# Optimization experiments

Measured on AMD Instinct MI355X. Metric: run time of the kernel, lower is better.

## Reference

```python
"""Hybrid decoder block: adaLN-conditioned macaron SwiGLU FFNs around a parallel, gate-merged pair of token mixers (chunkwise multi-scale retention and differential attention with ALiBi), followed by a final RMSNorm.

Inputs:  x (BATCH, SEQ, D_MODEL) float32, c (BATCH, D_MODEL) float32 conditioning vector, plus per-layer parameters stacked on a leading DEPTH axis.
Output:  (BATCH, SEQ, D_MODEL).
"""
import math
import jax, jax.numpy as jnp
from jax import lax

D_MODEL = 1024
BATCH = 8
SEQ = 2048
DEPTH = 1

RET_HEADS = 4
RET_QK_DIM = D_MODEL // RET_HEADS
RET_V_DIM = 2 * RET_QK_DIM
RET_CHUNK = 128
DIFF_HEAD_DIM = 64
DIFF_HEADS = D_MODEL // (2 * DIFF_HEAD_DIM)
DIFF_V_DIM = 2 * DIFF_HEAD_DIM
Q_BLOCK = 128
D_FF = 2816
N_BRANCH = 2
N_SUB = 3
N_MOD = 3
EPS = 1e-6

RET_QK_W = RET_HEADS * RET_QK_DIM
RET_V_W = RET_HEADS * RET_V_DIM
DIFF_QK_W = DIFF_HEADS * 2 * DIFF_HEAD_DIM
DIFF_V_W = DIFF_HEADS * DIFF_V_DIM
GATE_W = N_BRANCH * D_MODEL
IN_W = 2 * RET_QK_W + 2 * RET_V_W + 2 * DIFF_QK_W + DIFF_V_W + GATE_W
SPLIT_POINTS = (
    RET_QK_W,
    2 * RET_QK_W,
    2 * RET_QK_W + RET_V_W,
    2 * RET_QK_W + 2 * RET_V_W,
    2 * RET_QK_W + 2 * RET_V_W + DIFF_QK_W,
    2 * RET_QK_W + 2 * RET_V_W + 2 * DIFF_QK_W,
    2 * RET_QK_W + 2 * RET_V_W + 2 * DIFF_QK_W + DIFF_V_W,
)


def lambda_init(layer_idx):
    return 0.8 - 0.6 * math.exp(-0.3 * layer_idx)


def rmsnorm(x, g):
    xf = x.astype(jnp.float32)
    y = xf * lax.rsqrt(jnp.mean(xf * xf, axis=-1, keepdims=True) + EPS)
    return (y * g.astype(jnp.float32)).astype(x.dtype)


def modulate(x, g, shift, scale):
    return rmsnorm(x, g) * (1 + scale[:, None, :]) + shift[:, None, :]


def swiglu(h, w_in, w_out):
    a, b = jnp.split(h @ w_in, 2, axis=-1)
    return (jax.nn.silu(a) * b) @ w_out


def retention_chunkwise(q, k, v):
    """Causal multi-scale retention, chunkwise-recurrent form.
    q, k: (B, S, H, dk); v: (B, S, H, dv), float32. Returns (B, S, H, dv)."""
    B, S, H, dk = q.shape
    dv = v.shape[-1]
    C = RET_CHUNK
    N = S // C
    log_g = jnp.log1p(-jnp.exp2(-5.0 - jnp.arange(H, dtype=jnp.float32)))
    pos = jnp.arange(C, dtype=jnp.float32)
    rel = pos[:, None] - pos[None, :]
    decay_intra = jnp.where(rel[None] >= 0,
                            jnp.exp(jnp.maximum(rel, 0.0)[None] * log_g[:, None, None]),
                            0.0)
    xi = jnp.exp((pos + 1.0)[None, :] * log_g[:, None])[..., None]
    zeta = jnp.exp((C - 1.0 - pos)[None, :] * log_g[:, None])[..., None]
    g_chunk = jnp.exp(C * log_g)[:, None, None]

    def to_chunks(t):
        return t.reshape(B, N, C, H, t.shape[-1]).transpose(1, 0, 3, 2, 4)

    def step(R, inp):
        qc, kc, vc = inp
        intra = jnp.einsum('bhcd,bhsd->bhcs', qc, kc) * decay_intra
        o = (jnp.einsum('bhcs,bhse->bhce', intra, vc)
             + jnp.einsum('bhcd,bhde->bhce', qc, R) * xi)
        R = R * g_chunk + jnp.einsum('bhsd,bhse->bhde', kc * zeta, vc)
        return R, o

    R0 = jnp.zeros((B, H, dk, dv), jnp.float32)
    _, o = lax.scan(step, R0, (to_chunks(q), to_chunks(k), to_chunks(v)))
    return o.transpose(1, 0, 3, 2, 4).reshape(B, S, H, dv)


def diff_attention(q, k, v, lam):
    """Causal differential attention with ALiBi, swept over 128-query blocks.
    q, k: (B, H, 2, S, dh) float32; v: (B, H, S, dv) float32. Returns (B, S, H, dv)."""
    B, H, _, S, dh = q.shape
    dv = v.shape[-1]
    nb = S // Q_BLOCK
    scale = dh ** -0.5
    slopes = jnp.exp2(-8.0 * (jnp.arange(H, dtype=jnp.float32) + 1.0) / H)
    kpos = jnp.arange(S)

    def block(i):
        start = i * Q_BLOCK
        qb = lax.dynamic_slice_in_dim(q, start, Q_BLOCK, axis=3)
        qpos = start + jnp.arange(Q_BLOCK)
        dist = (qpos[:, None] - kpos[None, :]).astype(jnp.float32)
        bias = -slopes[:, None, None] * dist
        s = jnp.einsum('bhmqd,bhmkd->bhmqk', qb, k) * scale + bias[None, :, None]
        s = jnp.where(dist >= 0, s, -jnp.inf)
        p = jax.nn.softmax(s, axis=-1)
        a = p[:, :, 0] - lam * p[:, :, 1]
        return jnp.einsum('bhqk,bhkd->bhqd', a, v)

    o = lax.map(block, jnp.arange(nb))
    return o.transpose(1, 0, 3, 2, 4).reshape(B, S, H, dv)


def setup_inputs(seed: int = 0) -> dict:
    key = jax.random.key(seed)
    ks = jax.random.split(key, 18)
    L, D, F = DEPTH, D_MODEL, D_FF
    nrm = lambda k, shape, fan_in: jax.random.normal(k, shape, jnp.float32) * fan_in ** -0.5
    return {
        "x": jax.random.normal(ks[0], (BATCH, SEQ, D), jnp.float32),
        "c": jax.random.normal(ks[1], (BATCH, D), jnp.float32),
        "w_cond": nrm(ks[2], (L, D, N_SUB * N_MOD * D), D),
        "b_cond": 0.01 * jax.random.normal(ks[3], (L, N_SUB * N_MOD * D), jnp.float32),
        "g_norm": 1.0 + 0.02 * jax.random.normal(ks[4], (L, N_SUB, D), jnp.float32),
        "w_ffn1_in": nrm(ks[5], (L, D, 2 * F), D),
        "w_ffn1_out": nrm(ks[6], (L, F, D), F),
        "w_in": nrm(ks[7], (L, D, IN_W), D),
        "w_ret_out": nrm(ks[8], (L, RET_V_W, D), RET_V_W),
        "diff_lambda": 0.1 * jax.random.normal(ks[9], (L, 4, DIFF_HEAD_DIM), jnp.float32),
        "diff_subln": 1.0 + 0.02 * jax.random.normal(ks[10], (L, DIFF_V_DIM), jnp.float32),
        "w_diff_out": nrm(ks[11], (L, DIFF_V_W, D), DIFF_V_W),
        "w_out": nrm(ks[12], (L, D, D), D),
        "w_ffn2_in": nrm(ks[13], (L, D, 2 * F), D),
        "w_ffn2_out": nrm(ks[14], (L, F, D), F),
        "g_final": 1.0 + 0.02 * jax.random.normal(ks[15], (D,), jnp.float32),
    }


def reference(x, c, w_cond, b_cond, g_norm, w_ffn1_in, w_ffn1_out, w_in, w_ret_out,
              diff_lambda, diff_subln, w_diff_out, w_out, w_ffn2_in, w_ffn2_out, g_final):
    B, S, D = x.shape
    c_act = jax.nn.silu(c)
    for l in range(DEPTH):
        mod = (c_act @ w_cond[l] + b_cond[l]).reshape(B, N_SUB, N_MOD, D)

        h = modulate(x, g_norm[l, 0], mod[:, 0, 0], mod[:, 0, 1])
        x = x + 0.5 * mod[:, 0, 2][:, None, :] * swiglu(h, w_ffn1_in[l], w_ffn1_out[l])

        h = modulate(x, g_norm[l, 1], mod[:, 1, 0], mod[:, 1, 1])
        rq, rk, rv, rg, dq, dk_, dv_, gates = jnp.split(h @ w_in[l], SPLIT_POINTS, axis=-1)

        f32 = jnp.float32
        rq = rq.reshape(B, S, RET_HEADS, RET_QK_DIM).astype(f32)
        rk = rk.reshape(B, S, RET_HEADS, RET_QK_DIM).astype(f32) * RET_QK_DIM ** -0.5
        rv = rv.reshape(B, S, RET_HEADS, RET_V_DIM).astype(f32)
        ro = retention_chunkwise(rq, rk, rv)
        mu = jnp.mean(ro, axis=-1, keepdims=True)
        var = jnp.mean(jnp.square(ro - mu), axis=-1, keepdims=True)
        ro = ((ro - mu) * lax.rsqrt(var + EPS)).reshape(B, S, RET_V_W).astype(x.dtype)
        y_ret = (jax.nn.silu(rg) * ro) @ w_ret_out[l]

        lam_init = lambda_init(l)
        lp = diff_lambda[l].astype(f32)
        lam = jnp.exp(jnp.sum(lp[0] * lp[1])) - jnp.exp(jnp.sum(lp[2] * lp[3])) + lam_init
        dq = dq.reshape(B, S, DIFF_HEADS, 2, DIFF_HEAD_DIM).transpose(0, 2, 3, 1, 4).astype(f32)
        dk_ = dk_.reshape(B, S, DIFF_HEADS, 2, DIFF_HEAD_DIM).transpose(0, 2, 3, 1, 4).astype(f32)
        dv_ = dv_.reshape(B, S, DIFF_HEADS, DIFF_V_DIM).transpose(0, 2, 1, 3).astype(f32)
        do = diff_attention(dq, dk_, dv_, lam)
        do = rmsnorm(do, diff_subln[l]) * (1.0 - lam_init)
        y_diff = do.reshape(B, S, DIFF_V_W).astype(x.dtype) @ w_diff_out[l]

        gates = jax.nn.sigmoid(gates.reshape(B, S, N_BRANCH, D))
        y = gates[:, :, 0] * y_ret + gates[:, :, 1] * y_diff
        x = x + mod[:, 1, 2][:, None, :] * (y @ w_out[l])

        h = modulate(x, g_norm[l, 2], mod[:, 2, 0], mod[:, 2, 1])
        x = x + 0.5 * mod[:, 2, 2][:, None, :] * swiglu(h, w_ffn2_in[l], w_ffn2_out[l])

    return rmsnorm(x, g_final)
```

## Files before the change

### kernel.hip

```cpp
#include <hip/hip_runtime.h>
#include <hip/hip_cooperative_groups.h>
#include <cstdio>
#include <cstdint>
namespace cg = cooperative_groups;

#define LAS __attribute__((address_space(3)))
#define DI __device__ __forceinline__
typedef unsigned short bf16_t;
typedef short bf16x8 __attribute__((ext_vector_type(8)));
typedef float f32x4 __attribute__((ext_vector_type(4)));
typedef float f32x16 __attribute__((ext_vector_type(16)));
typedef unsigned u32x4 __attribute__((ext_vector_type(4)));
typedef unsigned u32x2 __attribute__((ext_vector_type(2)));
typedef short s16x4 __attribute__((ext_vector_type(4)));

constexpr int D = 1024, SEQ = 2048, NB = 8, M = NB * SEQ, FF = 2816, INW = 11264, NMOD = 9216;
constexpr int GB = 4, MG = GB * SEQ;
constexpr int C_RQ = 0, C_RK = 1024, C_RV = 2048, C_RG = 4096, C_DQ = 6144, C_DK = 7168, C_DV = 8192, C_GT = 9216;
constexpr float EPS = 1e-6f;
constexpr size_t MiB = 1u << 20;
constexpr size_t WS_CTL = 0, WS_BAR = 16384, CTL_ZERO = 65536, WS_MOD = 65536, WS_W1I = 1 * MiB, WS_W1O = 12 * MiB, WS_WIN = 18 * MiB, WS_WRO = 40 * MiB, WS_WDO = 44 * MiB, WS_WO = 46 * MiB,
                 WS_H = 48 * MiB, WS_BIG = 80 * MiB, WS_END = 256 * MiB;
constexpr int LDS_BYTES = 131072 + 256;

DI unsigned cvt_pk_bf16(float lo, float hi) { unsigned r; asm volatile("v_cvt_pk_bf16_f32 %0, %1, %2" : "=v"(r) : "v"(lo), "v"(hi)); return r; }
DI float bf_lo(unsigned w) { return __uint_as_float(w << 16); }
DI float bf_hi(unsigned w) { return __uint_as_float(w & 0xffff0000u); }
DI float sigmoidf_(float x) { return __builtin_amdgcn_rcpf(1.f + __expf(-x)); }
DI float siluf_(float x) { return x * sigmoidf_(x); }
DI unsigned char* opq(unsigned char* p) { asm volatile("" : "+s"(p)); return p; }
DI unsigned opqv(unsigned v) { asm volatile("" : "+v"(v)); return v; }
DI f32x16 zero16() { float z = 0.f; asm volatile("" : "+v"(z)); f32x16 r; _Pragma("unroll") for (int i = 0; i < 16; ++i) r[i] = z; return r; }
DI int opqi(int v) { asm volatile("" : "+s"(v)); return v; }
DI int olane() { int l; asm volatile("v_mbcnt_lo_u32_b32 %0, -1, 0\n\tv_mbcnt_hi_u32_b32 %0, -1, %0" : "=v"(l)); return l; }
DI float wave_sum(float v) {
    const int l = olane();
#pragma unroll
    for (int o = 1; o < 64; o <<= 1) v += __uint_as_float(__builtin_amdgcn_ds_bpermute((l ^ o) << 2, __float_as_uint(v)));
    return v;
}
DI float xhalf_sum(float v) { auto rr = __builtin_amdgcn_permlane32_swap(__float_as_uint(v), __float_as_uint(v), false, false); return __uint_as_float(rr[0]) + __uint_as_float(rr[1]); }
DI float xhalf_max(float v) { auto rr = __builtin_amdgcn_permlane32_swap(__float_as_uint(v), __float_as_uint(v), false, false); return fmaxf(__uint_as_float(rr[0]), __uint_as_float(rr[1])); }

namespace pg8 {
constexpr int BM = 256, BK = 64, HALF = 128, HTB = HALF * BK * 2, STAGE_BYTES = 8 * HTB, NXCD = 8, WGM = 8;
__host__ __device__ __forceinline__ int lds_byte(int r, int c) { const int st = (r >> 4) * 2 + (c >> 5), rr = r & 15, cc = c & 31, ob = rr * 64 + cc * 2; return st * 1024 + (ob ^ (((ob >> 9) & 1) << 5)); }
__host__ __device__ __forceinline__ void stage_rc(int b, int& R, int& C) { const int st = b / 1024, sb = b % 1024, swz = sb ^ (((sb >> 9) & 1) << 5); R = (st >> 1) * 16 + swz / 64; C = (st & 1) * 32 + (swz % 64) / 2; }
__host__ __device__ __forceinline__ int perm32(int rho) { const int n = rho >> 4, i = rho & 15; return 8 * (i >> 2) + 4 * n + (i & 3); }

struct Unit { int pm, pn; };
struct Gemm { const bf16_t* A; const bf16_t* Bt; int M, N, K, lda, ldb; };

struct StaticOrder {
    int nM, nN, nwg, G, c;
    __host__ __device__ void init(int M_, int N_, int G_, int c_) { nM = M_ / BM; nN = N_ / BM; nwg = nM * nN; G = G_; c = c_; }
    __host__ __device__ bool next(int i, Unit& u) const {
        const long L = (long)i * G + c; if (L >= nwg) return false;
        int wgid = (int)L; { const int q = nwg / NXCD, r = nwg % NXCD, xcd = wgid % NXCD, off = wgid / NXCD; wgid = (xcd < r ? xcd * (q + 1) : r * (q + 1) + (xcd - r) * q) + off; }
        const int nig = WGM * nN, gid = wgid / nig, fm = gid * WGM, gsz = (nM - fm) < WGM ? (nM - fm) : WGM;
        u.pm = fm + ((wgid % nig) % gsz); u.pn = (wgid % nig) / gsz; return true;
    }
};


struct EpiSwiglu {
    static constexpr bool PERM = true;
    bf16_t* U; int ldc;
    DI void operator()(const f32x4 (&acc)[2][2][4][2], const Unit& u, int wr, int wc, int fr, int fq) const {
        const int row0 = u.pm * BM + wr * 64 + fr, col0 = u.pn * 128 + wc * 32 + 8 * fq;
#pragma unroll
        for (int ai = 0; ai < 2; ++ai)
#pragma unroll
            for (int m = 0; m < 4; ++m) {
                bf16_t* rowp = U + (size_t)(row0 + ai * HALF + m * 16) * ldc + col0;
                const f32x4 a0 = acc[ai][0][m][0], a1 = acc[ai][0][m][1], b0 = acc[ai][1][m][0], b1 = acc[ai][1][m][1];
                float v[8];
#pragma unroll
                for (int i = 0; i < 4; ++i) { v[i] = siluf_(a0[i]) * b0[i]; v[4 + i] = siluf_(a1[i]) * b1[i]; }
                u32x4 w; w.x = cvt_pk_bf16(v[0], v[1]); w.y = cvt_pk_bf16(v[2], v[3]); w.z = cvt_pk_bf16(v[4], v[5]); w.w = cvt_pk_bf16(v[6], v[7]);
                *(u32x4*)rowp = w;
            }
    }
};
struct EpiResid {
    static constexpr bool PERM = false;
    const float* base; float* out; const float* gate; float coef; int b0;
    DI void operator()(const f32x4 (&acc)[2][2][4][2], const Unit& u, int wr, int wc, int fr, int fq) const {
        const int row0 = u.pm * BM + wr * 64 + fr, col0 = u.pn * BM + wc * 32 + 4 * fq;
        const float* gp = gate + (size_t)(b0 + (u.pm >> 3)) * NMOD + col0;
        f32x4 gv[2][2];
#pragma unroll
        for (int bj = 0; bj < 2; ++bj)
#pragma unroll
            for (int n = 0; n < 2; ++n) gv[bj][n] = *(const f32x4*)(gp + bj * HALF + n * 16) * coef;
#pragma unroll
        for (int ai = 0; ai < 2; ++ai)
#pragma unroll
            for (int m = 0; m < 4; ++m) {
                const size_t off = (size_t)(row0 + ai * HALF + m * 16) * D + col0;
#pragma unroll
                for (int bj = 0; bj < 2; ++bj)
#pragma unroll
                    for (int n = 0; n < 2; ++n) { const f32x4 x = *(const f32x4*)(base + off + bj * HALF + n * 16); *(f32x4*)(out + off + bj * HALF + n * 16) = x + gv[bj][n] * acc[ai][bj][m][n]; }
            }
    }
};
struct EpiProj {
    static constexpr bool PERM = true;
    bf16_t* P;
    DI void operator()(const f32x4 (&acc)[2][2][4][2], const Unit& u, int wr, int wc, int fr, int fq) const {
        const int row0 = u.pm * BM + wr * 64 + fr, col0 = u.pn * BM + wc * 32 + 8 * fq;
        const int t = u.pn >> 2; const int act = (t == 1) ? 1 : ((t == 4 || t == 5) ? 2 : ((t >= 9) ? 3 : ((t == 6) ? 4 : 0)));
        const float lgh = __builtin_amdgcn_logf(1.f - __builtin_amdgcn_exp2f(-5.f - (float)(u.pn & 3)));
#pragma unroll
        for (int ai = 0; ai < 2; ++ai)
#pragma unroll
            for (int m = 0; m < 4; ++m) {
                bf16_t* rowp = P + (size_t)(row0 + ai * HALF + m * 16) * INW + col0;
#pragma unroll
                for (int bj = 0; bj < 2; ++bj) {
                    f32x4 v0 = acc[ai][bj][m][0], v1 = acc[ai][bj][m][1];
                    if (act == 1) { const float f = 0.0625f * __builtin_amdgcn_exp2f(lgh * (float)(31 - ((row0 + m * 16) & 31))); v0 = v0 * f; v1 = v1 * f; }
                    else if (act == 4) { v0 = v0 * 0.18033688011112042f; v1 = v1 * 0.18033688011112042f; }
                    else if (act == 2) {
#pragma unroll
                        for (int i = 0; i < 4; ++i) { v0[i] = siluf_(v0[i]); v1[i] = siluf_(v1[i]); } }
                    else if (act == 3) {
#pragma unroll
                        for (int i = 0; i < 4; ++i) { v0[i] = sigmoidf_(v0[i]); v1[i] = sigmoidf_(v1[i]); } }
                    u32x4 w; w.x = cvt_pk_bf16(v0[0], v0[1]); w.y = cvt_pk_bf16(v0[2], v0[3]); w.z = cvt_pk_bf16(v1[0], v1[1]); w.w = cvt_pk_bf16(v1[2], v1[3]);
                    *(u32x4*)(rowp + bj * HALF) = w;
                }
            }
    }
};
struct EpiY {
    static constexpr bool PERM = true;
    bf16_t* P; int gcol; int add;
    DI void operator()(const f32x4 (&acc)[2][2][4][2], const Unit& u, int wr, int wc, int fr, int fq) const {
        const int row0 = u.pm * BM + wr * 64 + fr, col0 = u.pn * BM + wc * 32 + 8 * fq;
#pragma unroll
        for (int ai = 0; ai < 2; ++ai)
#pragma unroll
            for (int m = 0; m < 4; ++m) {
                bf16_t* rowp = P + (size_t)(row0 + ai * HALF + m * 16) * INW + col0;
#pragma unroll
                for (int bj = 0; bj < 2; ++bj) {
                    const f32x4 v0 = acc[ai][bj][m][0], v1 = acc[ai][bj][m][1];
                    const u32x4 g = *(const u32x4*)(rowp + gcol + bj * HALF);
                    float o[8];
                    o[0] = bf_lo(g.x) * v0[0]; o[1] = bf_hi(g.x) * v0[1]; o[2] = bf_lo(g.y) * v0[2]; o[3] = bf_hi(g.y) * v0[3];
                    o[4] = bf_lo(g.z) * v1[0]; o[5] = bf_hi(g.z) * v1[1]; o[6] = bf_lo(g.w) * v1[2]; o[7] = bf_hi(g.w) * v1[3];
                    if (add) { const u32x4 y = *(const u32x4*)(rowp + bj * HALF);
                        o[0] += bf_lo(y.x); o[1] += bf_hi(y.x); o[2] += bf_lo(y.y); o[3] += bf_hi(y.y); o[4] += bf_lo(y.z); o[5] += bf_hi(y.z); o[6] += bf_lo(y.w); o[7] += bf_hi(y.w); }
                    u32x4 w; w.x = cvt_pk_bf16(o[0], o[1]); w.y = cvt_pk_bf16(o[2], o[3]); w.z = cvt_pk_bf16(o[4], o[5]); w.w = cvt_pk_bf16(o[6], o[7]);
                    *(u32x4*)(rowp + bj * HALF) = w;
                }
            }
    }
};

template <class Epi, class Sched>
DI void gemm_phase(LAS unsigned char* lds, const Gemm g, const Sched& S, const Epi& E, const int wid) {
    const int lane = olane(), tid = wid * 64 + lane, wr = wid >> 2, wc = wid & 3, fr = lane & 15, fq = lane >> 4;
    const int K = g.K, nt = K / BK;
    unsigned voffA[2], voffB[2];
#pragma unroll
    for (int i = 0; i < 2; ++i) { int R, C; stage_rc(tid * 16 + i * 8192, R, C); const int Rb = Epi::PERM ? ((R & ~31) + perm32(R & 31)) : R;
        voffA[i] = (unsigned)(R * g.lda + C) * 2u; voffB[i] = (unsigned)(Rb * g.ldb + C) * 2u; }
    const size_t kstep = (size_t)(BK * 2);
    const size_t hsA = (size_t)HALF * g.lda * 2, hsB = (size_t)HALF * g.ldb * 2;
    const size_t tsA = 2 * hsA, tsB = 2 * hsB;
    const unsigned ldsw = (unsigned)wid * 1024u;
    const int aoff = lds_byte(wr * 64 + fr, fq * 8), boff = lds_byte(wc * 32 + fr, fq * 8);
#define PG8_SA(b, h) (((b) * 2 + (h)) * HTB)
#define PG8_SB(b, h) ((4 + (b) * 2 + (h)) * HTB)
#define PG8_STAGE(bufoff, gbase, voff) do { _Pragma("unroll") for (int _i = 0; _i < 2; ++_i) \
        __builtin_amdgcn_global_load_lds((const unsigned*)((const char*)(gbase) + (voff)[_i]), (LAS unsigned*)(lds + (bufoff) + ldsw + _i * 8192), 16, 0, 0); } while (0)
// ... 91 lines not shown
            const float base = (float)(64 * t + 4 * h - iq) * c2 - mrun;
            f32x16 st[2];
            { float bv = base;
#pragma unroll
              for (int kb = 0; kb < 2; ++kb)
#pragma unroll
                  for (int i = 0; i < 16; ++i) { st[kb][i] = bv; bv += ((i & 3) == 3) ? c2x5 : c2; } }
            { bf16x8 kf[8];
#pragma unroll
              for (int kb = 0; kb < 2; ++kb)
#pragma unroll
                  for (int ks = 0; ks < 4; ++ks) kf[kb * 4 + ks] = *(const LAS bf16x8*)((size_t)(ka ^ (32 * ks)) + kb * 8192);
              __builtin_amdgcn_sched_barrier(0);
#pragma unroll
              for (int ks = 0; ks < 4; ++ks)
#pragma unroll
                  for (int kb = 0; kb < 2; ++kb) st[kb] = MFMA32(kf[kb * 4 + ks], qf[ks], st[kb]); }
            s16x4 vl0[2], vh0[2], vl1[2], vh1[2];
            __builtin_amdgcn_sched_barrier(0);
            DV_LOAD(vl0, vh0, 0);
            __builtin_amdgcn_sched_barrier(0);
            if (DIAG && 64 * t + 63 > q0) {
                const int lim = iq - 64 * t - 4 * h;
#pragma unroll
                for (int kb = 0; kb < 2; ++kb)
#pragma unroll
                    for (int i = 0; i < 16; ++i) if (32 * kb + (i & 3) + 8 * (i >> 2) > lim) st[kb][i] = -INFINITY;
            }
            float mx = fmaxf(st[0][0], st[1][0]);
#pragma unroll
            for (int i = 1; i < 16; ++i) mx = fmaxf(mx, fmaxf(st[0][i], st[1][i]));
            mx = xhalf_max(mx);
            if (DIAG && first) {
                first = false; mrun = mx;
#pragma unroll
                for (int kb = 0; kb < 2; ++kb)
#pragma unroll
                    for (int i = 0; i < 16; ++i) st[kb][i] -= mx;
            } else if (__any(mx > 5.f)) {
                const float dl = fmaxf(mx, 0.f), alpha = __builtin_amdgcn_exp2f(-dl);
                mrun += dl; lrun *= alpha;
#pragma unroll
                for (int kb = 0; kb < 2; ++kb)
#pragma unroll
                    for (int i = 0; i < 16; ++i) st[kb][i] -= dl;
#pragma unroll
                for (int eb = 0; eb < 4; ++eb) o[eb] = o[eb] * alpha;
            }
            float ls = 0.f;
#pragma unroll
            for (int kb = 0; kb < 2; ++kb)
#pragma unroll
                for (int i = 0; i < 16; ++i) { const float p = __builtin_amdgcn_exp2f(st[kb][i]); st[kb][i] = p; ls += p; }
            lrun += ls;
            bf16x8 pf[4];
#pragma unroll
            for (int s = 0; s < 4; ++s) pf[s] = pack8(st[s >> 1], 8 * (s & 1));
            __builtin_amdgcn_sched_barrier(0);
            DV_LOAD(vl1, vh1, 1); __builtin_amdgcn_sched_barrier(0); DV_MMA(vl0, vh0, 0); __builtin_amdgcn_sched_barrier(0);
            DV_LOAD(vl0, vh0, 2); __builtin_amdgcn_sched_barrier(0); DV_MMA(vl1, vh1, 1); __builtin_amdgcn_sched_barrier(0);
            DV_LOAD(vl1, vh1, 3); __builtin_amdgcn_sched_barrier(0); DV_MMA(vl0, vh0, 2); __builtin_amdgcn_sched_barrier(0);
            DV_LOAD(vl0, vh0, 4); __builtin_amdgcn_sched_barrier(0); DV_MMA(vl1, vh1, 3); __builtin_amdgcn_sched_barrier(0);
            DV_LOAD(vl1, vh1, 5); __builtin_amdgcn_sched_barrier(0); DV_MMA(vl0, vh0, 4); __builtin_amdgcn_sched_barrier(0);
            DV_LOAD(vl0, vh0, 6); __builtin_amdgcn_sched_barrier(0); DV_MMA(vl1, vh1, 5); __builtin_amdgcn_sched_barrier(0);
            DV_LOAD(vl1, vh1, 7); __builtin_amdgcn_sched_barrier(0); DV_MMA(vl0, vh0, 6); __builtin_amdgcn_sched_barrier(0);
            DV_MMA(vl1, vh1, 7);
#undef DV_LOAD
#undef DV_MMA
}
DI void diff_unit(LAS unsigned char* lds, bf16_t* P, int b, int head, int qb, const LAS float* lamp, const float* subln, const int wid) {
    const int lane = olane(), r = lane & 31, h = lane >> 5;
    const int mp = wid >> 2, qg = wid & 3, q0 = 128 * qb + 32 * qg, iq = q0 + r;
    bf16_t* rowb = P + (size_t)b * SEQ * INW;
    bf16x8 qf[4];
    { const bf16_t* qp = rowb + (size_t)iq * INW + C_DQ + head * 128 + mp * 64 + 8 * h;
#pragma unroll
      for (int ks = 0; ks < 4; ++ks) qf[ks] = *(const bf16x8*)(qp + 16 * ks); }
    const int NT = 2 * (qb + 1);
    unsigned koff[2], voff[2];
#pragma unroll
    for (int i = 0; i < 2; ++i) { const int L = wid * 2 + i, row = 4 * L + (lane >> 4), p = lane & 15, ch = p ^ fsw(row);
        koff[i] = (unsigned)(row * INW + C_DK + head * 128 + ch * 8) * 2u; voff[i] = (unsigned)(row * INW + C_DV + head * 128 + ch * 8) * 2u; }
    const char* gb = (const char*)rowb;
    const float slope = __builtin_amdgcn_exp2f(-(float)(head + 1));
    const float c2 = slope * 1.4426950408889634f, c2x5 = 5.f * c2;
    const int fr_ = fsw(r);
    const unsigned K0 = 256 * r + 16 * ((8 * mp + h) ^ fr_);
    const int i16 = lane & 15, q4 = i16 >> 2, p4 = i16 & 3, gg = (lane >> 4) & 1;
    int vlow[2], ebx[4];
#pragma unroll
    for (int jh = 0; jh < 2; ++jh) vlow[jh] = 256 * (8 * jh + 4 * h + q4) + 16 * ((2 * gg + (p4 >> 1)) ^ (2 * jh + h)) + 8 * (p4 & 1);
#pragma unroll
    for (int eb = 0; eb < 4; ++eb) ebx[eb] = 64 * (eb ^ q4);
    const unsigned V0a = vlow[0] + 64 * q4, V0b = vlow[1] + 64 * q4;
    f32x16 o[4];
#pragma unroll
    for (int eb = 0; eb < 4; ++eb) o[eb] = zero16();
    float mrun = 0.f, lrun = 0.f; bool first = true;
#define DIFF_DMA(t, bi) do { const char* src_ = gb + (size_t)(t) * 64 * INW * 2; _Pragma("unroll") for (int i_ = 0; i_ < 2; ++i_) { \
        dma16(src_ + koff[i_], lds + (bi) * 32768 + (wid * 2 + i_) * 1024); dma16(src_ + voff[i_], lds + (bi) * 32768 + 16384 + (wid * 2 + i_) * 1024); } } while (0)
    WAITV0();
    DIFF_DMA(NT - 1, 0); DIFF_DMA(NT - 2, 1); if (NT > 2) DIFF_DMA(NT - 3, 2);
    for (int it = 0; it < 2; ++it) {
        const int t = NT - 1 - it;
        if (it + 2 < NT) asm volatile("s_waitcnt vmcnt(8)\n\ts_barrier" ::: "memory");
        else if (it + 1 < NT) asm volatile("s_waitcnt vmcnt(4)\n\ts_barrier" ::: "memory");
        else asm volatile("s_waitcnt vmcnt(0)\n\ts_barrier" ::: "memory");
        if (it + 3 < NT) DIFF_DMA(t - 3, (it + 3) & 3);
        if (64 * t <= q0 + 31) diff_tile<true>(o, mrun, lrun, first, qf, lds, it & 3, K0, V0a, V0b, t, iq, h, q0, c2, c2x5);
    }
    for (int it = 2; it < NT; ++it) {
        const int t = NT - 1 - it;
        if (it + 2 < NT) asm volatile("s_waitcnt vmcnt(8)\n\ts_barrier" ::: "memory");
        else if (it + 1 < NT) asm volatile("s_waitcnt vmcnt(4)\n\ts_barrier" ::: "memory");
        else asm volatile("s_waitcnt vmcnt(0)\n\ts_barrier" ::: "memory");
        if (it + 3 < NT) DIFF_DMA(t - 3, (it + 3) & 3);
        diff_tile<false>(o, mrun, lrun, first, qf, lds, it & 3, K0, V0a, V0b, t, iq, h, q0, c2, c2x5);
    }
#undef DIFF_DMA
    { const float lt = xhalf_sum(lrun), inv = 1.f / lt;
#pragma unroll
      for (int eb = 0; eb < 4; ++eb) o[eb] = o[eb] * inv; }
    __syncthreads();
    LAS float* X = (LAS float*)(lds + qg * 16384);
    const int lane3 = olane();
    if (mp == 1) {
#pragma unroll
        for (int eb = 0; eb < 4; ++eb)
#pragma unroll
            for (int i = 0; i < 16; ++i) X[(eb * 16 + i) * 64 + lane3] = o[eb][i];
    }
    __syncthreads();
    if (mp == 0) {
        const int lane2 = olane(), h2 = lane2 >> 5, iq2 = q0 + (lane2 & 31);
        const float lam = lamp[0];
        float ss = 0.f;
#pragma unroll
        for (int eb = 0; eb < 4; ++eb)
#pragma unroll
            for (int i = 0; i < 16; ++i) { const float d = o[eb][i] - lam * X[(eb * 16 + i) * 64 + lane2]; o[eb][i] = d; ss += d * d; }
        ss = xhalf_sum(ss);
        const float rs = __builtin_amdgcn_rsqf(ss * (1.f / 128.f) + EPS) * 0.8f;
        bf16_t* op = rowb + (size_t)iq2 * INW + C_DQ + head * 128 + 4 * h2;
#pragma unroll
        for (int eb = 0; eb < 4; ++eb)
#pragma unroll
            for (int g4 = 0; g4 < 4; ++g4) { const int e = 32 * eb + 8 * g4; const f32x4 w = *(const f32x4*)(subln + e + 4 * h2);
                u32x2 v; v.x = cvt_pk_bf16(o[eb][4 * g4 + 0] * rs * w[0], o[eb][4 * g4 + 1] * rs * w[1]); v.y = cvt_pk_bf16(o[eb][4 * g4 + 2] * rs * w[2], o[eb][4 * g4 + 3] * rs * w[3]);
                *(u32x2*)(op + e) = v; }
    }
    __syncthreads();
}

template <bool DIAG>
DI void ret_tile(f32x16 (&o)[8], const bf16x8 (&qf)[8], LAS unsigned char* lds, const int bufi, const unsigned K0, const unsigned V0a, const unsigned V0b, LAS float* XS, LAS const float* XP,
                 const int t, const int iq, const int h, const int q0, const float lg) {
#define RV_LOAD(L, Hh, g_) do { _Pragma("unroll") for (int e3 = 0; e3 < 4; ++e3) { L[e3] = vtr((LAS const unsigned char*)(size_t)(va0 ^ (64 * e3)) + 256 * ((g_) & 1) + 16384 * ((g_) >> 1)); Hh[e3] = vtr((LAS const unsigned char*)(size_t)(va1 ^ (64 * e3)) + 256 * ((g_) & 1) + 16384 * ((g_) >> 1)); } } while (0)
#define RV_MMA(L, Hh, g_) do { _Pragma("unroll") for (int e3 = 0; e3 < 4; ++e3) { const bf16x8 vf = __builtin_shufflevector(L[e3], Hh[e3], 0, 1, 2, 3, 4, 5, 6, 7); o[4 * ((g_) & 1) + e3] = MFMA32(vf, pf[(g_) >> 1], o[4 * ((g_) & 1) + e3]); } } while (0)
    const bool live = !DIAG || (32 * t <= q0 + 31);
    const unsigned kbase = (unsigned)(size_t)lds + bufi * 49152;
    const unsigned ka = opqv(kbase + K0), va0 = opqv(kbase + 16384 + V0a), va1 = opqv(kbase + 16384 + V0b);
    f32x16 st = zero16();
    if (live) {
        { bf16x8 kf[8];
#pragma unroll
          for (int ks = 0; ks < 8; ++ks) kf[ks] = *(const LAS bf16x8*)(size_t)(ka ^ (32 * ks));
          __builtin_amdgcn_sched_barrier(0);
#pragma unroll
          for (int ks = 0; ks < 8; ++ks) st = MFMA32(kf[ks], qf[ks], st); }
#pragma unroll
        for (int i = 0; i < 16; ++i) XS[i * 64] = st[i];
    }
    __syncthreads();
    if (live) {
#pragma unroll
        for (int i = 0; i < 16; ++i) st[i] += XP[i * 64];
        const float rowf = __builtin_amdgcn_exp2f(lg * (float)(iq - 32 * t - 31));
#pragma unroll
        for (int i = 0; i < 16; ++i) st[i] *= rowf;
        if (DIAG && 32 * t + 31 > q0) {
            const int lim = iq - 32 * t - 4 * h;
#pragma unroll
            for (int i = 0; i < 16; ++i) if ((i & 3) + 8 * (i >> 2) > lim) st[i] = 0.f;
        }
        bf16x8 pf[2];
        pf[0] = pack8(st, 0); pf[1] = pack8(st, 8);
        s16x4 vl0[4], vh0[4], vl1[4], vh1[4];
        __builtin_amdgcn_sched_barrier(0);
        RV_LOAD(vl0, vh0, 0); __builtin_amdgcn_sched_barrier(0);
        RV_LOAD(vl1, vh1, 1); __builtin_amdgcn_sched_barrier(0); RV_MMA(vl0, vh0, 0); __builtin_amdgcn_sched_barrier(0);
        RV_LOAD(vl0, vh0, 2); __builtin_amdgcn_sched_barrier(0); RV_MMA(vl1, vh1, 1); __builtin_amdgcn_sched_barrier(0);
        RV_LOAD(vl1, vh1, 3); __builtin_amdgcn_sched_barrier(0); RV_MMA(vl0, vh0, 2); __builtin_amdgcn_sched_barrier(0);
        RV_MMA(vl1, vh1, 3);
    }
#undef RV_LOAD
#undef RV_MMA
}
DI void ret_unit(LAS unsigned char* lds, bf16_t* P, int b, int head, int qb, const int wid) {
    const int lane = olane(), r = lane & 31, h = lane >> 5;
    const int hh = wid >> 2, qg = wid & 3, q0 = 128 * qb + 32 * qg, iq = q0 + r;
    bf16_t* rowb = P + (size_t)b * SEQ * INW;
    bf16x8 qf[8];
    { const bf16_t* qp = rowb + (size_t)iq * INW + C_RQ + head * 256 + 128 * hh + 8 * h;
#pragma unroll
      for (int ks = 0; ks < 8; ++ks) qf[ks] = *(const bf16x8*)(qp + 16 * ks); }
    const int NT = 4 * (qb + 1);
    unsigned goff[6];
#pragma unroll
    for (int i = 0; i < 6; ++i) { const int L = wid * 6 + i;
        if (L < 16) { const int row = 2 * L + (lane >> 5), pos = lane & 31, ch = (pos & 16) + ((pos & 15) ^ fsw(row)); goff[i] = (unsigned)(row * INW + C_RK + head * 256 + ch * 8) * 2u; }
        else { const int row = L - 16, ch = (lane & 48) + ((lane & 15) ^ fsw(row)); goff[i] = (unsigned)(row * INW + C_RV + head * 512 + ch * 8) * 2u; } }
    const char* gb = (const char*)rowb;
    const float lg = __builtin_amdgcn_logf(1.f - __builtin_amdgcn_exp2f(-5.f - (float)head));
    const int fr_ = fsw(r);
    const int i16 = lane & 15, q4 = i16 >> 2, p4 = i16 & 3, gg = (lane >> 4) & 1;
    int vlow[2], ebx[4];
#pragma unroll
    for (int jh = 0; jh < 2; ++jh) vlow[jh] = 1024 * (8 * jh + 4 * h + q4) + 16 * ((2 * gg + (p4 >> 1)) ^ (2 * jh + h)) + 8 * (p4 & 1) + 512 * hh;
#pragma unroll
    for (int e3 = 0; e3 < 4; ++e3) ebx[e3] = 64 * (e3 ^ q4);
    const unsigned V0a = vlow[0] + 64 * q4, V0b = vlow[1] + 64 * q4;
    const unsigned K0 = 512 * r + 256 * hh + 16 * (h ^ fr_);
    LAS float* XS = (LAS float*)(lds + 98304 + wid * 4096) + lane;
    LAS const float* XP = (LAS const float*)(lds + 98304 + (wid ^ 4) * 4096) + lane;
    f32x16 o[8];
#pragma unroll
    for (int eb = 0; eb < 8; ++eb) o[eb] = zero16();
#define RET_DMA(t, bi) do { const char* src_ = gb + (size_t)(t) * 32 * INW * 2; _Pragma("unroll") for (int i_ = 0; i_ < 6; ++i_) dma16(src_ + goff[i_], lds + (bi) * 49152 + (wid * 6 + i_) * 1024); } while (0)
    RET_DMA(0, 0);
    for (int t = 0; t < NT; ++t) {
        WAITV0(); __syncthreads();
        if (t + 1 < NT) RET_DMA(t + 1, (t + 1) & 1);
        ret_tile<true>(o, qf, lds, t & 1, K0, V0a, V0b, XS, XP, t, iq, h, q0, lg);
    }
#undef RET_DMA
    float s1 = 0.f, s2 = 0.f;
#pragma unroll
    for (int eb = 0; eb < 8; ++eb)
#pragma unroll
        for (int i = 0; i < 16; ++i) { const float v = o[eb][i]; s1 += v; s2 += v * v; }
    s1 = xhalf_sum(s1); s2 = xhalf_sum(s2);
    __syncthreads();
    LAS float* ST = (LAS float*)lds;
    const int lane2 = olane(), r2 = lane2 & 31, h2 = lane2 >> 5, iq2 = q0 + r2;
    if (h2 == 0) { ST[(wid * 32 + r2) * 2] = s1; ST[(wid * 32 + r2) * 2 + 1] = s2; }
    __syncthreads();
    { const float t1 = s1 + ST[((wid ^ 4) * 32 + r2) * 2], t2 = s2 + ST[((wid ^ 4) * 32 + r2) * 2 + 1];
      const float mean = t1 * (1.f / 512.f); const float var = fmaxf(t2 * (1.f / 512.f) - mean * mean, 0.f);
      const float rstd = __builtin_amdgcn_rsqf(var + EPS);
      bf16_t* op = rowb + (size_t)iq2 * INW + C_RG + head * 512 + 256 * hh + 4 * h2;
#pragma unroll
      for (int eb = 0; eb < 8; ++eb)
#pragma unroll
          for (int g4 = 0; g4 < 4; ++g4) { bf16_t* pp = op + 32 * eb + 8 * g4; const u32x2 gq = *(const u32x2*)pp;
              u32x2 v; v.x = cvt_pk_bf16((o[eb][4 * g4 + 0] - mean) * rstd * bf_lo(gq.x), (o[eb][4 * g4 + 1] - mean) * rstd * bf_hi(gq.x));
              v.y = cvt_pk_bf16((o[eb][4 * g4 + 2] - mean) * rstd * bf_lo(gq.y), (o[eb][4 * g4 + 3] - mean) * rstd * bf_hi(gq.y));
              *(u32x2*)pp = v; } }
    __syncthreads();
}
}

DI void tr_item(const float* W, int K, int N, bf16_t* WT, int mode, LAS float* scr, int item, int lane) {
    const int nblk = N / 32, kb = item / nblk, nb = item % nblk, k0 = 64 * kb, n0 = 32 * nb;
    int rowbase = n0;
    if (mode) { const int which = n0 / FF, j = n0 - which * FF; rowbase = 256 * (j / 128) + 128 * which + (j % 128); }
#pragma unroll 8
    for (int i = 0; i < 32; ++i) { const int kk = 2 * i + (lane >> 5); scr[kk * 33 + (lane & 31)] = W[(size_t)(k0 + kk) * N + n0 + (lane & 31)]; }
    asm volatile("s_waitcnt lgkmcnt(0)" ::: "memory");
    const int c = lane & 7;
#pragma unroll
    for (int j = 0; j < 4; ++j) { const int n = (lane >> 3) + 8 * j; const LAS float* s = scr + (8 * c) * 33 + n;
        u32x4 o; o.x = cvt_pk_bf16(s[0 * 33], s[1 * 33]); o.y = cvt_pk_bf16(s[2 * 33], s[3 * 33]); o.z = cvt_pk_bf16(s[4 * 33], s[5 * 33]); o.w = cvt_pk_bf16(s[6 * 33], s[7 * 33]);
        *(u32x4*)(WT + (size_t)(rowbase + n) * K + k0 + 8 * c) = o; }
    asm volatile("s_waitcnt lgkmcnt(0)" ::: "memory");
}
DI void modulate_rows(const float* X, const float* g, const float* modsub, bf16_t* H, int ngw, const int wid) {
    const int lane = olane(), gw = opqi(blockIdx.x * 8 + wid);
    for (int m = gw; m < M; m += ngw) {
        const float* shift = modsub + (size_t)(m >> 11) * NMOD; const float* scale = shift + D;
        const f32x4* xr = (const f32x4*)(X + (size_t)m * D) + lane;
        f32x4 v[4]; float ss = 0.f;
#pragma unroll
        for (int j = 0; j < 4; ++j) { v[j] = xr[64 * j]; ss += (v[j].x * v[j].x + v[j].y * v[j].y) + (v[j].z * v[j].z + v[j].w * v[j].w); }
        const float rstd = __builtin_amdgcn_rsqf(wave_sum(ss) * (1.f / D) + EPS);
#pragma unroll
        for (int j = 0; j < 4; ++j) { const int k = 4 * (lane + 64 * j);
            const f32x4 gv = *(const f32x4*)(g + k), sc = *(const f32x4*)(scale + k), sh = *(const f32x4*)(shift + k);
            const f32x4 y = (v[j] * rstd * gv) * (sc + 1.f) + sh;
            u32x2 w; w.x = cvt_pk_bf16(y.x, y.y); w.y = cvt_pk_bf16(y.z, y.w);
            *(u32x2*)(H + (size_t)m * D + k) = w; }
    }
}

#define XB_TMO      128
#define XB_XCNT(j)  (256  + 64 * (j))
#define XB_XSUB(j)  (1280 + 64 * (j))
#define XB_XGEN(j)  (2304 + 64 * (j))
#define XB_TOP      3328
#define XB_TOPGEN   3392
#define XCD_BAR_WORDS 3456
#define XB_SPIN_CAP (1u << 18)
DI unsigned xb_ld(unsigned* p)              { return __hip_atomic_load(p, __ATOMIC_RELAXED, __HIP_MEMORY_SCOPE_AGENT); }
DI unsigned xb_add(unsigned* p, unsigned v) { return __hip_atomic_fetch_add(p, v, __ATOMIC_RELAXED, __HIP_MEMORY_SCOPE_AGENT); }
DI unsigned xb_xcc_id() { return (unsigned)__builtin_amdgcn_s_getreg((3 << 11) | 20) & 0xFu; }
#define XB_SPIN(cond, bar) do { unsigned _sp = 0; while (cond) { __builtin_amdgcn_s_sleep(1); \
    if ((++_sp & 255u) == 0u) { if (xb_ld(&(bar)[XB_TMO])) break; if (_sp > XB_SPIN_CAP) { atomicAdd(&(bar)[XB_TMO], 1u); break; } } } } while (0)
struct XcdBarrier { unsigned* bar; unsigned x; volatile LAS unsigned* st; };
DI XcdBarrier xcd_barrier_post(unsigned* bar, volatile LAS unsigned* st, bool lead) {
    XcdBarrier b; b.bar = bar; b.x = xb_xcc_id(); b.st = st;
    if (lead) (void)xb_add(&bar[XB_XCNT(b.x)], 1u);
    return b;
}
DI void xcd_barrier_complete(unsigned* bar, unsigned x, unsigned& nloc, unsigned& nx) {
    const unsigned G = gridDim.x * gridDim.y * gridDim.z;
    unsigned sum, cnt, mine, sp = 0u;
    for (;;) {
        sum = 0u; cnt = 0u; mine = 0u;
#pragma unroll
        for (unsigned j = 0; j < 16; ++j) { const unsigned c = xb_ld(&bar[XB_XCNT(j)]); sum += c; cnt += (c > 0u) ? 1u : 0u; mine = (j == x) ? c : mine; }
        if (sum == G) break;
        __builtin_amdgcn_s_sleep(1);
        if ((++sp & 255u) == 0u) { if (xb_ld(&bar[XB_TMO])) break; if (sp > XB_SPIN_CAP) { atomicAdd(&bar[XB_TMO], 1u); break; } }
    }
    nloc = mine > 0u ? mine : 1u; nx = cnt > 0u ? cnt : 1u;
}
DI void xcd_barrier(const XcdBarrier& b, bool lead) {
    asm volatile("s_waitcnt vmcnt(0)" ::: "memory");
    __syncthreads();
    if (lead) {
        unsigned* bar = b.bar;
        __builtin_amdgcn_s_waitcnt(0);
        unsigned nloc = b.st[0], nx = b.st[1];
        if (nloc == 0u) { xcd_barrier_complete(bar, b.x, nloc, nx); b.st[0] = nloc; b.st[1] = nx; }
        const unsigned old = xb_add(&bar[XB_XSUB(b.x)], 1u);
        const unsigned gen = old / nloc;
        if (old + 1u == (gen + 1u) * nloc) {
            __builtin_amdgcn_fence(__ATOMIC_RELEASE, "agent");
            asm volatile("s_waitcnt vmcnt(0)" ::: "memory");
            const unsigned og = xb_add(&bar[XB_TOP], 1u);
            const unsigned tg = og / nx;
            if (og + 1u == (tg + 1u) * nx) xb_add(&bar[XB_TOPGEN], 1u);
            else XB_SPIN(xb_ld(&bar[XB_TOPGEN]) == tg, bar);
            __builtin_amdgcn_fence(__ATOMIC_ACQUIRE, "agent");
            xb_add(&bar[XB_XGEN(b.x)], 1u);
            asm volatile("s_waitcnt vmcnt(0)" ::: "memory");
        } else {
            XB_SPIN(xb_ld(&bar[XB_XGEN(b.x)]) == gen, bar);
            __builtin_amdgcn_fence(__ATOMIC_ACQUIRE, "agent");
            asm volatile("s_waitcnt vmcnt(0)" ::: "memory");
        }
    }
    __syncthreads();
}

struct Args { const float* in[16]; float* out; unsigned char* ws; };

__global__ void __launch_bounds__(512, 2) mega(Args a) {
    extern __shared__ __attribute__((aligned(16))) unsigned char lds_raw[];
    LAS unsigned char* lds = (LAS unsigned char*)lds_raw;
    cg::grid_group grid = cg::this_grid();
    const int wid = __builtin_amdgcn_readfirstlane((int)threadIdx.x >> 6);
    const int G = gridDim.x, ngw = G * 8;
    unsigned char* ws = a.ws;
    const float* x_in = a.in[0];
    float* out = a.out;
#define mod ((float*)(opq(ws) + WS_MOD))
#define ctl ((unsigned*)(opq(ws) + WS_CTL))
#define W1I ((bf16_t*)(opq(ws) + WS_W1I))
#define W1O ((bf16_t*)(opq(ws) + WS_W1O))
#define WIN ((bf16_t*)(opq(ws) + WS_WIN))
#define WRO ((bf16_t*)(opq(ws) + WS_WRO))
#define WDO ((bf16_t*)(opq(ws) + WS_WDO))
#define WO ((bf16_t*)(opq(ws) + WS_WO))
#define H ((bf16_t*)(opq(ws) + WS_H))
#define BIG ((bf16_t*)(opq(ws) + WS_BIG))
    LAS unsigned* sflag = (LAS unsigned*)(lds + 131072);
    if (wid == 0) { const int l0 = olane(); if (l0 < 8) sflag[l0] = 0u; }
    __syncthreads();
    const XcdBarrier xbar = xcd_barrier_post((unsigned*)(ws + WS_BAR), (volatile LAS unsigned*)(sflag + 2), wid == 0 && olane() == 0);
#define GSYNC() xcd_barrier(xbar, wid == 0 && olane() == 0)

    for (int item = blockIdx.x; item < NMOD / 64; item += G) {
        const int lane = olane(), tid = wid * 64 + lane;
        LAS float* cs = (LAS float*)lds; LAS float* red = (LAS float*)(lds + 32768);
        for (int i = tid; i < NB * D; i += 512) cs[i] = siluf_(a.in[1][i]);
        __syncthreads();
        const int col = item * 64 + lane, k0 = wid * 128;
        float acc[8];
// ... 129 lines not shown
```

Measured before the change: 1.731 ms.

## Software-pipeline retention tiles: split K/V buffers, precompute next QK, single barrier

Restructures the retention inner loop so the next tile's QK partial scores are computed and exchanged through LDS while the current tile's PV MFMAs run. K and V get separate double buffers with K prefetched two tiles ahead, which removes one of the two barriers per tile. Cross-wave partial scores are now exchanged in bf16 instead of fp32, halving LDS traffic at some precision cost. The bf16 pack helper also switches from inline asm to a compiler builtin, and the PV load/MMA interleave is finer grained without sched barriers.

```diff
diff --git a/kernel.hip b/kernel.hip
--- a/kernel.hip
+++ b/kernel.hip
@@ -23,7 +23,8 @@
                  WS_H = 48 * MiB, WS_BIG = 80 * MiB, WS_END = 256 * MiB;
 constexpr int LDS_BYTES = 131072 + 256;
 
-DI unsigned cvt_pk_bf16(float lo, float hi) { unsigned r; asm volatile("v_cvt_pk_bf16_f32 %0, %1, %2" : "=v"(r) : "v"(lo), "v"(hi)); return r; }
+typedef float f32x2_t __attribute__((ext_vector_type(2))); typedef __bf16 bf16x2_t __attribute__((ext_vector_type(2)));
+DI unsigned cvt_pk_bf16(float lo, float hi) { f32x2_t v = {lo, hi}; bf16x2_t b = __builtin_convertvector(v, bf16x2_t); return __builtin_bit_cast(unsigned, b); }
 DI float bf_lo(unsigned w) { return __uint_as_float(w << 16); }
 DI float bf_hi(unsigned w) { return __uint_as_float(w & 0xffff0000u); }
 DI float sigmoidf_(float x) { return __builtin_amdgcn_rcpf(1.f + __expf(-x)); }
@@ -421,50 +422,6 @@
     __syncthreads();
 }
 
-template <bool DIAG>
-DI void ret_tile(f32x16 (&o)[8], const bf16x8 (&qf)[8], LAS unsigned char* lds, const int bufi, const unsigned K0, const unsigned V0a, const unsigned V0b, LAS float* XS, LAS const float* XP,
-                 const int t, const int iq, const int h, const int q0, const float lg) {
-#define RV_LOAD(L, Hh, g_) do { _Pragma("unroll") for (int e3 = 0; e3 < 4; ++e3) { L[e3] = vtr((LAS const unsigned char*)(size_t)(va0 ^ (64 * e3)) + 256 * ((g_) & 1) + 16384 * ((g_) >> 1)); Hh[e3] = vtr((LAS const unsigned char*)(size_t)(va1 ^ (64 * e3)) + 256 * ((g_) & 1) + 16384 * ((g_) >> 1)); } } while (0)
-#define RV_MMA(L, Hh, g_) do { _Pragma("unroll") for (int e3 = 0; e3 < 4; ++e3) { const bf16x8 vf = __builtin_shufflevector(L[e3], Hh[e3], 0, 1, 2, 3, 4, 5, 6, 7); o[4 * ((g_) & 1) + e3] = MFMA32(vf, pf[(g_) >> 1], o[4 * ((g_) & 1) + e3]); } } while (0)
-    const bool live = !DIAG || (32 * t <= q0 + 31);
-    const unsigned kbase = (unsigned)(size_t)lds + bufi * 49152;
-    const unsigned ka = opqv(kbase + K0), va0 = opqv(kbase + 16384 + V0a), va1 = opqv(kbase + 16384 + V0b);
-    f32x16 st = zero16();
-    if (live) {
-        { bf16x8 kf[8];
-#pragma unroll
-          for (int ks = 0; ks < 8; ++ks) kf[ks] = *(const LAS bf16x8*)(size_t)(ka ^ (32 * ks));
-          __builtin_amdgcn_sched_barrier(0);
-#pragma unroll
-          for (int ks = 0; ks < 8; ++ks) st = MFMA32(kf[ks], qf[ks], st); }
-#pragma unroll
-        for (int i = 0; i < 16; ++i) XS[i * 64] = st[i];
-    }
-    __syncthreads();
-    if (live) {
-#pragma unroll
-        for (int i = 0; i < 16; ++i) st[i] += XP[i * 64];
-        const float rowf = __builtin_amdgcn_exp2f(lg * (float)(iq - 32 * t - 31));
-#pragma unroll
-        for (int i = 0; i < 16; ++i) st[i] *= rowf;
-        if (DIAG && 32 * t + 31 > q0) {
-            const int lim = iq - 32 * t - 4 * h;
-#pragma unroll
-            for (int i = 0; i < 16; ++i) if ((i & 3) + 8 * (i >> 2) > lim) st[i] = 0.f;
-        }
-        bf16x8 pf[2];
-        pf[0] = pack8(st, 0); pf[1] = pack8(st, 8);
-        s16x4 vl0[4], vh0[4], vl1[4], vh1[4];
-        __builtin_amdgcn_sched_barrier(0);
-        RV_LOAD(vl0, vh0, 0); __builtin_amdgcn_sched_barrier(0);
-        RV_LOAD(vl1, vh1, 1); __builtin_amdgcn_sched_barrier(0); RV_MMA(vl0, vh0, 0); __builtin_amdgcn_sched_barrier(0);
-        RV_LOAD(vl0, vh0, 2); __builtin_amdgcn_sched_barrier(0); RV_MMA(vl1, vh1, 1); __builtin_amdgcn_sched_barrier(0);
-        RV_LOAD(vl1, vh1, 3); __builtin_amdgcn_sched_barrier(0); RV_MMA(vl0, vh0, 2); __builtin_amdgcn_sched_barrier(0);
-        RV_MMA(vl1, vh1, 3);
-    }
-#undef RV_LOAD
-#undef RV_MMA
-}
 DI void ret_unit(LAS unsigned char* lds, bf16_t* P, int b, int head, int qb, const int wid) {
     const int lane = olane(), r = lane & 31, h = lane >> 5;
     const int hh = wid >> 2, qg = wid & 3, q0 = 128 * qb + 32 * qg, iq = q0 + r;
@@ -483,26 +440,74 @@
     const float lg = __builtin_amdgcn_logf(1.f - __builtin_amdgcn_exp2f(-5.f - (float)head));
     const int fr_ = fsw(r);
     const int i16 = lane & 15, q4 = i16 >> 2, p4 = i16 & 3, gg = (lane >> 4) & 1;
-    int vlow[2], ebx[4];
-#pragma unroll
-    for (int jh = 0; jh < 2; ++jh) vlow[jh] = 1024 * (8 * jh + 4 * h + q4) + 16 * ((2 * gg + (p4 >> 1)) ^ (2 * jh + h)) + 8 * (p4 & 1) + 512 * hh;
-#pragma unroll
-    for (int e3 = 0; e3 < 4; ++e3) ebx[e3] = 64 * (e3 ^ q4);
-    const unsigned V0a = vlow[0] + 64 * q4, V0b = vlow[1] + 64 * q4;
+    const unsigned V0a = 1024 * (4 * h + q4) + 16 * ((2 * gg + (p4 >> 1)) ^ h) + 8 * (p4 & 1) + 512 * hh + 64 * q4;
+    const unsigned V0b = 1024 * (8 + 4 * h + q4) + 16 * ((2 * gg + (p4 >> 1)) ^ (2 + h)) + 8 * (p4 & 1) + 512 * hh + 64 * q4;
     const unsigned K0 = 512 * r + 256 * hh + 16 * (h ^ fr_);
-    LAS float* XS = (LAS float*)(lds + 98304 + wid * 4096) + lane;
-    LAS const float* XP = (LAS const float*)(lds + 98304 + (wid ^ 4) * 4096) + lane;
+    const unsigned xs_w = (unsigned)(size_t)lds + 98304 + wid * 2048 + lane * 16, xs_r = (unsigned)(size_t)lds + 98304 + (wid ^ 4) * 2048 + lane * 16;
     f32x16 o[8];
 #pragma unroll
     for (int eb = 0; eb < 8; ++eb) o[eb] = zero16();
-#define RET_DMA(t, bi) do { const char* src_ = gb + (size_t)(t) * 32 * INW * 2; _Pragma("unroll") for (int i_ = 0; i_ < 6; ++i_) dma16(src_ + goff[i_], lds + (bi) * 49152 + (wid * 6 + i_) * 1024); } while (0)
-    RET_DMA(0, 0);
+#define RET_DMA_K(t, bi) do { const char* src_ = gb + (size_t)(t) * 32 * INW * 2; _Pragma("unroll") for (int i_ = 0; i_ < 6; ++i_) if (wid * 6 + i_ < 16) dma16(src_ + goff[i_], lds + (bi) * 16384 + (wid * 6 + i_) * 1024); } while (0)
+#define RET_DMA_V(t, bi) do { const char* src_ = gb + (size_t)(t) * 32 * INW * 2; _Pragma("unroll") for (int i_ = 0; i_ < 6; ++i_) if (wid * 6 + i_ >= 16) dma16(src_ + goff[i_], lds + 32768 + (bi) * 32768 + (wid * 6 + i_ - 16) * 1024); } while (0)
+#define RET_QK(dst, bi) do { const unsigned ka_ = opqv((unsigned)(size_t)lds + (bi) * 16384 + K0); bf16x8 kf_[8]; \
+        _Pragma("unroll") for (int ks = 0; ks < 8; ++ks) kf_[ks] = *(const LAS bf16x8*)(size_t)(ka_ ^ (32 * ks)); \
+        _Pragma("unroll") for (int ks = 0; ks < 8; ++ks) dst = MFMA32(kf_[ks], qf[ks], dst); } while (0)
+#define RET_XW(src, bi) do { u32x4 w0_, w1_; w0_.x = cvt_pk_bf16(src[0], src[1]); w0_.y = cvt_pk_bf16(src[2], src[3]); w0_.z = cvt_pk_bf16(src[4], src[5]); w0_.w = cvt_pk_bf16(src[6], src[7]); \
+        w1_.x = cvt_pk_bf16(src[8], src[9]); w1_.y = cvt_pk_bf16(src[10], src[11]); w1_.z = cvt_pk_bf16(src[12], src[13]); w1_.w = cvt_pk_bf16(src[14], src[15]); \
+        *(LAS u32x4*)(size_t)(xs_w + (bi) * 16384) = w0_; *(LAS u32x4*)(size_t)(xs_w + (bi) * 16384 + 1024) = w1_; } while (0)
+    WAITV0();
+    RET_DMA_K(0, 0); RET_DMA_V(0, 0); RET_DMA_K(1, 1);
+    asm volatile("s_waitcnt vmcnt(0) lgkmcnt(0)\n\ts_barrier" ::: "memory");
+    f32x16 sown = zero16();
+    RET_QK(sown, 0);
+    RET_XW(sown, 0);
     for (int t = 0; t < NT; ++t) {
-        WAITV0(); __syncthreads();
-        if (t + 1 < NT) RET_DMA(t + 1, (t + 1) & 1);
-        ret_tile<true>(o, qf, lds, t & 1, K0, V0a, V0b, XS, XP, t, iq, h, q0, lg);
-    }
-#undef RET_DMA
+        asm volatile("s_waitcnt vmcnt(0) lgkmcnt(0)\n\ts_barrier" ::: "memory");
+        if (t + 1 < NT) RET_DMA_V(t + 1, (t + 1) & 1);
+        if (t + 2 < NT) RET_DMA_K(t + 2, t & 1);
+        const bool live_t = (32 * t <= q0 + 31), live_n = (t + 1 < NT) && (32 * (t + 1) <= q0 + 31);
+        f32x16 snext = zero16();
+        if (live_n) RET_QK(snext, (t + 1) & 1);
+        if (live_t) {
+            const unsigned va0 = opqv((unsigned)(size_t)lds + 32768 + (t & 1) * 32768 + V0a), va1 = opqv((unsigned)(size_t)lds + 32768 + (t & 1) * 32768 + V0b);
+            const u32x4 x0 = *(const LAS u32x4*)(size_t)(xs_r + (t & 1) * 16384), x1 = *(const LAS u32x4*)(size_t)(xs_r + (t & 1) * 16384 + 1024);
+            const float rowf = __builtin_amdgcn_exp2f(lg * (float)(iq - 32 * t - 31));
+            f32x16 st;
+            st[0] = sown[0] + bf_lo(x0.x); st[1] = sown[1] + bf_hi(x0.x); st[2] = sown[2] + bf_lo(x0.y); st[3] = sown[3] + bf_hi(x0.y);
+            st[4] = sown[4] + bf_lo(x0.z); st[5] = sown[5] + bf_hi(x0.z); st[6] = sown[6] + bf_lo(x0.w); st[7] = sown[7] + bf_hi(x0.w);
+            st[8] = sown[8] + bf_lo(x1.x); st[9] = sown[9] + bf_hi(x1.x); st[10] = sown[10] + bf_lo(x1.y); st[11] = sown[11] + bf_hi(x1.y);
+            st[12] = sown[12] + bf_lo(x1.z); st[13] = sown[13] + bf_hi(x1.z); st[14] = sown[14] + bf_lo(x1.w); st[15] = sown[15] + bf_hi(x1.w);
+#pragma unroll
+            for (int i = 0; i < 16; ++i) st[i] *= rowf;
+            if (32 * t + 31 > q0) {
+                const int lim = iq - 32 * t - 4 * h;
+#pragma unroll
+                for (int i = 0; i < 16; ++i) if ((i & 3) + 8 * (i >> 2) > lim) st[i] = 0.f;
+            }
+            bf16x8 pf[2];
+            pf[0] = pack8(st, 0); pf[1] = pack8(st, 8);
+            s16x4 vl0[2], vh0[2], vl1[2], vh1[2];
+#define RV_LOAD(L, Hh, g_) do { _Pragma("unroll") for (int e2 = 0; e2 < 2; ++e2) { const int eb_ = 2 * ((g_) & 3) + e2; L[e2] = vtr((LAS const unsigned char*)(size_t)(va0 ^ (64 * (eb_ & 3))) + 256 * (eb_ >> 2) + 16384 * ((g_) >> 2)); Hh[e2] = vtr((LAS const unsigned char*)(size_t)(va1 ^ (64 * (eb_ & 3))) + 256 * (eb_ >> 2) + 16384 * ((g_) >> 2)); } } while (0)
+#define RV_MMA(L, Hh, g_) do { _Pragma("unroll") for (int e2 = 0; e2 < 2; ++e2) { const int eb_ = 2 * ((g_) & 3) + e2; const bf16x8 vf = __builtin_shufflevector(L[e2], Hh[e2], 0, 1, 2, 3, 4, 5, 6, 7); o[eb_] = MFMA32(vf, pf[(g_) >> 2], o[eb_]); } } while (0)
+            RV_LOAD(vl0, vh0, 0);
+            RV_LOAD(vl1, vh1, 1); RV_MMA(vl0, vh0, 0);
+            RV_LOAD(vl0, vh0, 2); RV_MMA(vl1, vh1, 1);
+            RV_LOAD(vl1, vh1, 3); RV_MMA(vl0, vh0, 2);
+            RV_LOAD(vl0, vh0, 4); RV_MMA(vl1, vh1, 3);
+            RV_LOAD(vl1, vh1, 5); RV_MMA(vl0, vh0, 4);
+            RV_LOAD(vl0, vh0, 6); RV_MMA(vl1, vh1, 5);
+            RV_LOAD(vl1, vh1, 7); RV_MMA(vl0, vh0, 6);
+            RV_MMA(vl1, vh1, 7);
+#undef RV_LOAD
+#undef RV_MMA
+        }
+        if (live_n) RET_XW(snext, (t + 1) & 1);
+        sown = snext;
+    }
+#undef RET_DMA_K
+#undef RET_DMA_V
+#undef RET_QK
+#undef RET_XW
     float s1 = 0.f, s2 = 0.f;
 #pragma unroll
     for (int eb = 0; eb < 8; ++eb)
```

Result: no change. 1.711 ms (-1.2%).
